# Optimization experiments

Measured on AMD Instinct MI355X. Metric: run time of the kernel, lower is better.

Reference implementation:

```python
import jax, jax.numpy as jnp
from jax import lax
import numpy as np

D_MODEL = 1024
BATCH = 8
SEQ = 2048
DEPTH = 2

GRID_W = 64
CTX_LEN = 256
BRANCH_WIDTH = 512
N_BRANCH = 3
LRU_WIDTH = BRANCH_WIDTH
LRU_BLOCKS = 8
LRU_BLOCK = LRU_WIDTH // LRU_BLOCKS
LRU_C = 8.0
CONV_W = 4
CONV_LEFT = 2
HG_HEADS = 4
HG_DK = 128
HG_DV = BRANCH_WIDTH // HG_HEADS
HG_QK = HG_HEADS * HG_DK
HG_WIDTH = HG_HEADS * HG_DV
HG_CHUNK = 64
NA_HEADS = 8
NA_DH = BRANCH_WIDTH // NA_HEADS
NA_WIDTH = NA_HEADS * NA_DH
WIN_R = 8
WIN_C = 16
ROPE_BASE = 10000.0
MASK_VALUE = -1e30
D_FF = 4 * D_MODEL
EPS = 1e-6
PROJ_SIZES = (LRU_WIDTH, LRU_WIDTH, HG_QK, 2 * HG_QK, HG_WIDTH, HG_WIDTH, 3 * NA_WIDTH, N_BRANCH * D_MODEL)
D_IN = sum(PROJ_SIZES)


F32 = jnp.float32


def rms_norm(x, g):
    x32 = x.astype(F32)
    y = x32 * lax.rsqrt(jnp.mean(jnp.square(x32), axis=-1, keepdims=True) + EPS)
    return (y * g.astype(F32)).astype(x.dtype)


def modulation(cond, w, b):
    m = (jax.nn.silu(cond) @ w + b)[..., None, :]
    return jnp.split(m, 6, axis=-1)


def split_projection(p):
    idx = np.cumsum(PROJ_SIZES)[:-1].tolist()
    return jnp.split(p, idx, axis=-1)


def centred_depthwise_conv(x, w, b):
    T = x.shape[1]
    xp = jnp.pad(x, ((0, 0), (CONV_LEFT, CONV_W - 1 - CONV_LEFT), (0, 0)))
    out = b
    for j in range(CONV_W):
        out = out + xp[:, j:j + T] * w[j]
    return out


def _lin_combine(left, right):
    a_l, b_l = left
    a_r, b_r = right
    return a_l * a_r, a_r * b_l + b_r


def linear_scan(a, b, h0, reverse):
    a_cum, h = lax.associative_scan(_lin_combine, (a, b), reverse=reverse, axis=1)
    if h0 is not None:
        h = h + a_cum * h0[:, None]
    return h


def rglru_branch(x_in, gate_in, conv_w, conv_b, wa, ba, wx, bx, lam, h0):
    B, T, _ = x_in.shape
    xc = centred_depthwise_conv(x_in, conv_w, conv_b).astype(F32)
    xb = xc.reshape(B, T, LRU_BLOCKS, LRU_BLOCK)
    r = jax.nn.sigmoid(jnp.einsum('btni,dnio->dbtno', xb, wa.astype(F32)).reshape(2, B, T, LRU_WIDTH) + ba.astype(F32)[:, None, None])
    i = jax.nn.sigmoid(jnp.einsum('btni,dnio->dbtno', xb, wx.astype(F32)).reshape(2, B, T, LRU_WIDTH) + bx.astype(F32)[:, None, None])
    log_a = -LRU_C * r * jax.nn.softplus(-lam.astype(F32))[:, None, None]
    a = jnp.exp(log_a)
    b = jnp.sqrt(-jnp.expm1(2.0 * log_a)) * (i * xc[None])
    h0f, h0b = (None, None) if h0 is None else (h0[0], h0[1])
    hf = linear_scan(a[0], b[0], h0f, False)
    hb = linear_scan(a[1], b[1], h0b, True)
    y = ((hf + hb) * jax.nn.gelu(gate_in.astype(F32))).astype(x_in.dtype)
    return y, jnp.stack([hf[:, -1], hb[:, 0]])


def gated_linear_chunks(q, k, v, g, s0):
    B, T, H, _ = q.shape
    n = T // HG_CHUNK

    def chunks(t):
        return t.reshape(B, n, HG_CHUNK, H, t.shape[-1]).transpose(1, 0, 3, 2, 4)

    qc, kc, vc = chunks(q), chunks(k), chunks(v)
    bc = jnp.cumsum(chunks(g), axis=3)
    incl = jnp.tril(jnp.ones((HG_CHUNK, HG_CHUNK), dtype=bool))

    def step(S, inp):
        qi, ki, vi, bi = inp
        diff = bi[:, :, :, None, :] - bi[:, :, None, :, :]
        decay = jnp.where(incl[:, :, None], jnp.exp(jnp.minimum(diff, 0.0)), 0.0)
        att = jnp.einsum('bhtd,bhsd,bhtsd->bhts', qi, ki, decay)
        o = att @ vi + jnp.einsum('bhtd,bhde->bhte', qi * jnp.exp(bi), S)
        b_last = bi[:, :, -1:, :]
        S = jnp.exp(b_last[:, :, 0, :, None]) * S + jnp.einsum('bhsd,bhse->bhde', ki * jnp.exp(b_last - bi), vi)
        return S, o

    s_fin, o = lax.scan(step, s0, (qc, kc, vc, bc))
    return o.transpose(1, 0, 3, 2, 4).reshape(B, T, H, -1), s_fin


def hgrn2_direction(q, f_raw, v, lb, s0, reverse):
    f = lb + (1.0 - lb) * jax.nn.sigmoid(f_raw)
    g = jnp.log(f)
    k = 1.0 - f
    if reverse:
        q, k, v, g = (jnp.flip(t, axis=1) for t in (q, k, v, g))
    o, s = gated_linear_chunks(q, k, v, g, s0)
    if reverse:
        o = jnp.flip(o, axis=1)
    return o, s


def hgrn2_branch(q_raw, f_raw, i_raw, og_raw, lb, norm_g, s0):
    B, T, _ = q_raw.shape
    q = jax.nn.silu(q_raw.astype(F32)).reshape(B, T, HG_HEADS, HG_DK)
    f = f_raw.astype(F32).reshape(B, T, 2, HG_HEADS, HG_DK)
    v = i_raw.astype(F32).reshape(B, T, HG_HEADS, HG_DV)
    lbh = lb.reshape(2, HG_HEADS, HG_DK)
    if s0 is None:
        s0 = jnp.zeros((2, B, HG_HEADS, HG_DK, HG_DV), F32)
    o_f, s_f = hgrn2_direction(q, f[:, :, 0], v, lbh[0], s0[0], False)
    o_b, s_b = hgrn2_direction(q, f[:, :, 1], v, lbh[1], s0[1], True)
    o = rms_norm(o_f + o_b, norm_g) * jax.nn.sigmoid(og_raw.astype(F32).reshape(B, T, HG_HEADS, HG_DV))
    return o.reshape(B, T, HG_WIDTH).astype(q_raw.dtype), jnp.stack([s_f, s_b])


def na_heads(qkv, q_g, k_g):
    B, T, _ = qkv.shape
    qkv = qkv.reshape(B, T, 3, NA_HEADS, NA_DH)
    return rms_norm(qkv[:, :, 0], q_g), rms_norm(qkv[:, :, 1], k_g), qkv[:, :, 2]


def axial_rope(x):
    T, dh = x.shape[1], x.shape[-1]
    half = dh // 2
    nf = half // 2
    t = jnp.arange(T)
    inv_freq = ROPE_BASE ** (-jnp.arange(nf, dtype=F32) / nf)

    def rotate(xh, pos):
        ang = pos.astype(F32)[:, None] * inv_freq
        cos = jnp.cos(ang)[None, :, None, :]
        sin = jnp.sin(ang)[None, :, None, :]
        x1 = xh[..., :nf].astype(F32)
        x2 = xh[..., nf:].astype(F32)
        return jnp.concatenate([x1 * cos - x2 * sin, x2 * cos + x1 * sin], axis=-1)

    out = jnp.concatenate([rotate(x[..., :half], t // GRID_W), rotate(x[..., half:], t % GRID_W)], axis=-1)
    return out.astype(x.dtype)


def neighbourhood_attention(q, k, v, q_plain, k_ctx, v_ctx, rpb):
    B, T, H, dh = q.shape
    rows = T // GRID_W
    wr = min(WIN_R, rows)
    scale = dh ** -0.5
    r = jnp.arange(rows)
    key_rows = jnp.clip(r - wr // 2, 0, rows - wr)[:, None] + jnp.arange(wr)
    col = jnp.arange(GRID_W)
    c_start = jnp.clip(col - WIN_C // 2, 0, GRID_W - WIN_C)
    col_ok = (col[None, :] >= c_start[:, None]) & (col[None, :] < c_start[:, None] + WIN_C)
    d_row = key_rows - r[:, None] + (WIN_R - 1)
    d_col = jnp.clip(col[None, :] - col[:, None], -(WIN_C - 1), WIN_C - 1) + (WIN_C - 1)
    bias = rpb.astype(F32)[:, d_row[:, None, :, None], d_col[None, :, None, :]]

    qg = q.reshape(B, rows, GRID_W, H, dh)
    kg = k.reshape(B, rows, GRID_W, H, dh)[:, key_rows]
    vg = v.reshape(B, rows, GRID_W, H, dh)[:, key_rows]
    s_loc = jnp.einsum('brqhd,brwchd->bhrqwc', qg, kg).astype(F32) * scale + bias[None]
    s_loc = jnp.where(col_ok[:, None, :], s_loc, MASK_VALUE)
    s_ctx = jnp.einsum('brqhd,blhd->bhrql', q_plain.reshape(B, rows, GRID_W, H, dh), k_ctx).astype(F32) * scale
    n_loc = wr * GRID_W
    s = jnp.concatenate([s_loc.reshape(B, H, rows, GRID_W, n_loc), s_ctx], axis=-1)
    p = jax.nn.softmax(s, axis=-1).astype(v.dtype)
    p_loc = p[..., :n_loc].reshape(B, H, rows, GRID_W, wr, GRID_W)
    p_ctx = p[..., n_loc:]
    o = jnp.einsum('bhrqwc,brwchd->brqhd', p_loc, vg) + jnp.einsum('bhrql,blhd->brqhd', p_ctx, v_ctx)
    return o.reshape(B, T, H * dh)


def context_attention(q, k, v):
    B, L, H, dh = q.shape
    s = jnp.einsum('bqhd,bkhd->bhqk', q, k).astype(F32) * dh ** -0.5
    p = jax.nn.softmax(s, axis=-1).astype(v.dtype)
    return jnp.einsum('bhqk,bkhd->bqhd', p, v).reshape(B, L, H * dh)


def merge_branches(ya, yb, yc, gate_raw, w_branch, w_out):
    ys = jnp.stack([ya, yb, yc], axis=-2)
    proj = jnp.einsum('btnw,nwd->btnd', ys, w_branch)
    g = jax.nn.sigmoid(gate_raw.reshape(gate_raw.shape[:-1] + (N_BRANCH, D_MODEL)))
    return jnp.sum(g * proj, axis=-2) @ w_out


def sq_relu_ffn(u, w1, w2):
    return jnp.square(jax.nn.relu(u @ w1)) @ w2


def setup_inputs(seed: int = 0) -> dict:
    key = jax.random.key(seed)
    ks = jax.random.split(key, 26)

    def nrm(k, shape, s):
        return jax.random.normal(k, shape, F32) * s

    a0 = jax.random.uniform(ks[15], (DEPTH, 2, LRU_WIDTH), F32, 0.9, 0.999)
    root = a0 ** (1.0 / LRU_C)
    lru_lambda = jnp.log(root) - jnp.log1p(-root)
    return {
        'x': nrm(ks[0], (BATCH, SEQ, D_MODEL), 1.0),
        'c': nrm(ks[1], (BATCH, D_MODEL), 1.0),
        'ctx': nrm(ks[2], (BATCH, CTX_LEN, D_MODEL), 1.0),
        'c_ctx': nrm(ks[3], (D_MODEL,), 1.0),
        'ada_w': nrm(ks[4], (DEPTH, D_MODEL, 6 * D_MODEL), 0.5 * D_MODEL ** -0.5),
        'ada_b': nrm(ks[5], (DEPTH, 6 * D_MODEL), 0.02),
        'norm1_g': 1.0 + nrm(ks[6], (DEPTH, D_MODEL), 0.02),
        'norm2_g': 1.0 + nrm(ks[7], (DEPTH, D_MODEL), 0.02),
        'w_in': nrm(ks[8], (DEPTH, D_MODEL, D_IN), D_MODEL ** -0.5),
        'conv_w': nrm(ks[9], (DEPTH, CONV_W, LRU_WIDTH), CONV_W ** -0.5),
        'conv_b': nrm(ks[10], (DEPTH, LRU_WIDTH), 0.02),
        'lru_wa': nrm(ks[11], (DEPTH, 2, LRU_BLOCKS, LRU_BLOCK, LRU_BLOCK), LRU_BLOCK ** -0.5),
        'lru_ba': nrm(ks[12], (DEPTH, 2, LRU_WIDTH), 0.02),
        'lru_wx': nrm(ks[13], (DEPTH, 2, LRU_BLOCKS, LRU_BLOCK, LRU_BLOCK), LRU_BLOCK ** -0.5),
        'lru_bx': nrm(ks[14], (DEPTH, 2, LRU_WIDTH), 0.02),
        'lru_lambda': lru_lambda,
        'hg_lb_logits': nrm(ks[16], (2, DEPTH, HG_QK), 0.1),
        'hg_norm_g': 1.0 + nrm(ks[17], (DEPTH, HG_DV), 0.02),
        'na_q_norm_g': 1.0 + nrm(ks[18], (DEPTH, NA_DH), 0.02),
        'na_k_norm_g': 1.0 + nrm(ks[19], (DEPTH, NA_DH), 0.02),
        'na_rpb': nrm(ks[20], (DEPTH, NA_HEADS, 2 * WIN_R - 1, 2 * WIN_C - 1), 0.1),
        'w_branch': nrm(ks[21], (DEPTH, N_BRANCH, BRANCH_WIDTH, D_MODEL), BRANCH_WIDTH ** -0.5),
        'w_out': nrm(ks[22], (DEPTH, D_MODEL, D_MODEL), D_MODEL ** -0.5),
        'ffn_w1': nrm(ks[23], (DEPTH, D_MODEL, D_FF), D_MODEL ** -0.5),
        'ffn_w2': nrm(ks[24], (DEPTH, D_FF, D_MODEL), D_FF ** -0.5),
    }


# ... rest of the reference not shown
```

## Files before the change

### kernel.hip

```cpp
#include <hip/hip_runtime.h>
#include <hip/hip_cooperative_groups.h>
#include <stdint.h>
#include <stdio.h>
namespace cg = cooperative_groups;

#define LAS __attribute__((address_space(3)))
typedef unsigned short bf16_t;
typedef short bf16x8 __attribute__((ext_vector_type(8)));
typedef float f32x4 __attribute__((ext_vector_type(4)));
typedef unsigned u32x4 __attribute__((ext_vector_type(4)));
typedef unsigned u32x2 __attribute__((ext_vector_type(2)));

constexpr int DM = 1024, NB = 8, SEQ = 2048, CTXL = 256, NLAT = NB * SEQ, NCTX = NB * CTXL, NTOK = NLAT + NCTX;
constexpr int PW = 5120, DIN = 8192, DFF = 4096;
constexpr int C_AX = 0, C_AG = 512, C_BQ = 1024, C_BF = 1536, C_BI = 2560, C_BO = 3072, C_CQ = 3584, C_CK = 4096, C_CV = 4608;
constexpr int LDS_BYTES = 163840;
constexpr size_t WS_WIN = 0;
constexpr size_t WS_WB = WS_WIN + (size_t)DIN * DM * 2;
constexpr size_t WS_WO = WS_WB + (size_t)3 * DM * 512 * 2;
constexpr size_t WS_W1 = WS_WO + (size_t)DM * DM * 2;
constexpr size_t WS_W2 = WS_W1 + (size_t)DFF * DM * 2;
constexpr size_t WS_U = WS_W2 + (size_t)DM * DFF * 2;
constexpr size_t WS_P = WS_U + (size_t)NTOK * DM * 2;
constexpr size_t WS_HC = WS_P + (size_t)NTOK * PW * 2;
// ... 387 lines not shown
        const float* src = row < NLAT ? hlat + (size_t)row * DM : hctx + (size_t)(row - NLAT) * DM;
        const int mr = row < NLAT ? (row >> 11) : 8;
        const float* md = mod + (size_t)(l * 9 + mr) * 6144 + modoff;
        f32x4 v[4]; float ss = 0.f;
#pragma unroll
        for (int i = 0; i < 4; ++i) { v[i] = *(const f32x4*)(src + i * 256 + lane * 4);
            if (slab != nullptr && row >= NLAT) { const size_t o = (size_t)(row - NLAT) * DM + i * 256 + lane * 4; const f32x4 gg = *(const f32x4*)(slabgate + i * 256 + lane * 4);
                const f32x4 s4 = (*(const f32x4*)(slab + o) + *(const f32x4*)(slab + o + (size_t)NCTX * DM)) + (*(const f32x4*)(slab + o + (size_t)2 * NCTX * DM) + *(const f32x4*)(slab + o + (size_t)3 * NCTX * DM));
                v[i] += gg * s4; if (hwrite != nullptr) *(f32x4*)(hwrite + o) = v[i]; }
            ss += v[i][0] * v[i][0] + v[i][1] * v[i][1] + v[i][2] * v[i][2] + v[i][3] * v[i][3]; }
#pragma unroll
        for (int o = 32; o >= 1; o >>= 1) ss += __shfl_xor(ss, o);
        const float rstd = rsqrtf(ss * (1.0f / 1024.0f) + 1e-6f);
#pragma unroll
        for (int i = 0; i < 4; ++i) { const int cidx = i * 256 + lane * 4; const f32x4 gg = *(const f32x4*)(g + cidx), sh = *(const f32x4*)(md + cidx), scv = *(const f32x4*)(md + 1024 + cidx);
            float o4[4];
#pragma unroll
            for (int j = 0; j < 4; ++j) o4[j] = (v[i][j] * rstd * gg[j]) * (1.0f + scv[j]) + sh[j];
            u32x2 wv; wv.x = pack2(o4[0], o4[1]); wv.y = pack2(o4[2], o4[3]);
            *(u32x2*)(U + (size_t)row * DM + cidx) = wv; }
    }
}
__device__ __forceinline__ void phase_hg_final(const Params& p, int l, int nrows, int wg, int nwg) {
    const int tid = tid_(); const int w = tid >> 6, lane = tid & 63; bf16_t* P = (bf16_t*)(PF(ws) + WS_P);
    const int hd = lane >> 4, e8 = (lane & 15) * 8; const float* png = PF(hg_norm_g);
    float ng[8];
#pragma unroll
    for (int i = 0; i < 8; ++i) ng[i] = png[l * 128 + e8 + i];
    for (int row = wg * 8 + w; row < nrows; row += nwg * 8) {
        bf16_t* rp = P + (size_t)row * PW;
        float a[8], b[8], og[8]; unpack8(*(const u32x4*)(rp + C_BF + hd * 128 + e8), a); unpack8(*(const u32x4*)(rp + C_BF + 512 + hd * 128 + e8), b); unpack8(*(const u32x4*)(rp + C_BO + hd * 128 + e8), og);
        float ss = 0.f;
#pragma unroll
        for (int i = 0; i < 8; ++i) { a[i] += b[i]; ss += a[i] * a[i]; }
        ss += __shfl_xor(ss, 1); ss += __shfl_xor(ss, 2); ss += __shfl_xor(ss, 4); ss += __shfl_xor(ss, 8);
        const float rstd = rsqrtf(ss * (1.0f / 128.0f) + 1e-6f);
        float y[8];
#pragma unroll
        for (int i = 0; i < 8; ++i) y[i] = a[i] * rstd * ng[i] * sigmoidf_(og[i]);
        *(u32x4*)(rp + C_BO + hd * 128 + e8) = pack8(y);
    }
}

__device__ __forceinline__ size_t agg_idx(int b, int gch, int dir, int which, int ch) { return ((((size_t)b * 36 + gch) * 2 + dir) * 2 + which) * 512 + ch; }
__device__ __forceinline__ float gelu_tanh(float x) { const float u = 0.7978845608028654f * (x + 0.044715f * x * x * x); const float th = 1.0f - 2.0f / (1.0f + __expf(2.0f * u)); return 0.5f * x * (1.0f + th); }
__device__ __forceinline__ void lru_tile(const Params& p, int l, LAS unsigned char* lds, int item, int mode, int& staged_nb) {
    LAS bf16_t* Wl = (LAS bf16_t*)lds;
    LAS bf16_t* Xb = Wl + 256 * 72;
    LAS float* Xf = (LAS float*)(lds + 46080);
    LAS float* Av = Xf + 4096;
    LAS float* Bv = Av + 8192;
    bf16_t* P = (bf16_t*)(PF(ws) + WS_P); float* AGG = (float*)(PF(ws) + WS_AGG);
    const int tid = tid_(), w = tid >> 6, lane = tid & 63, l16 = lane & 15, q4 = lane >> 4;
    const int nb = item & 7, rest = item >> 3, gch = rest % 36, b = rest / 36;
    const bool isctx = gch < 4; const int chunk = isctx ? gch : gch - 4, L = isctx ? CTXL : SEQ;
    const size_t seqrow0 = isctx ? (size_t)NLAT + b * CTXL : (size_t)b * SEQ; const int t0 = chunk * 64;
    if (staged_nb != nb) { const float* pwx = PF(lru_wx); const float* pwa = PF(lru_wa);
        for (int e = tid; e < 4 * 64 * 64; e += 512) { const int mat = e >> 12, i = (e >> 6) & 63, c = e & 63; const int dir = mat >> 1, kind = mat & 1;
            const float* W = kind ? pwx : pwa; const float v = W[((size_t)((l * 2 + dir) * 8 + nb) * 64 + i) * 64 + c];
            const int op = dir * 128 + (c >> 4) * 32 + kind * 16 + (c & 15);
            Wl[op * 72 + i] = (bf16_t)f2bf(v); }
        staged_nb = nb;
    }
    {
        const int t = tid >> 3, c8 = (tid & 7) * 8, ch = nb * 64 + c8, tt = t0 + t;
        float a8[8]; const float* pcb = PF(conv_b); const float* pcw = PF(conv_w);
        { const f32x4 b0 = *(const f32x4*)(pcb + l * 512 + ch), b1 = *(const f32x4*)(pcb + l * 512 + ch + 4);
#pragma unroll
          for (int i = 0; i < 4; ++i) { a8[i] = b0[i]; a8[4 + i] = b1[i]; } }
#pragma unroll
        for (int j = 0; j < 4; ++j) { const int ts = tt + j - 2;
            if (ts >= 0 && ts < L) { float xv[8]; unpack8(*(const u32x4*)(P + (seqrow0 + ts) * PW + C_AX + ch), xv);
                const f32x4 w0 = *(const f32x4*)(pcw + (l * 4 + j) * 512 + ch), w1 = *(const f32x4*)(pcw + (l * 4 + j) * 512 + ch + 4);
#pragma unroll
                for (int i = 0; i < 4; ++i) { a8[i] += xv[i] * w0[i]; a8[4 + i] += xv[4 + i] * w1[i]; } } }
#pragma unroll
        for (int i = 0; i < 8; ++i) Xf[t * 64 + c8 + i] = a8[i];
        *(LAS u32x4*)(Xb + t * 72 + c8) = pack8(a8);
    }
    __syncthreads();
    {
        const int dir = w >> 2, c = (w & 3) * 16 + l16, ch = nb * 64 + c;
        f32x4 acc[4][2];
#pragma unroll
        for (int mg = 0; mg < 4; ++mg) { acc[mg][0] = (f32x4){0.f, 0.f, 0.f, 0.f}; acc[mg][1] = (f32x4){0.f, 0.f, 0.f, 0.f}; }
#pragma unroll
        for (int ks = 0; ks < 2; ++ks) {
            const bf16x8 B0 = *(const LAS bf16x8*)(Wl + (w * 32 + l16) * 72 + ks * 32 + q4 * 8), B1 = *(const LAS bf16x8*)(Wl + (w * 32 + 16 + l16) * 72 + ks * 32 + q4 * 8);
#pragma unroll
            for (int mg = 0; mg < 4; ++mg) { const bf16x8 A = *(const LAS bf16x8*)(Xb + (mg * 16 + l16) * 72 + ks * 32 + q4 * 8);
                acc[mg][0] = mfma16(A, B0, acc[mg][0]); acc[mg][1] = mfma16(A, B1, acc[mg][1]); }
        }
        const float ba = PF(lru_ba)[(l * 2 + dir) * 512 + ch], bx = PF(lru_bx)[(l * 2 + dir) * 512 + ch], lam = PF(lru_lambda)[(l * 2 + dir) * 512 + ch];
        const float sp = log1pf(expf(-lam));
#pragma unroll
        for (int mg = 0; mg < 4; ++mg)
#pragma unroll
            for (int j = 0; j < 4; ++j) { const int t = mg * 16 + q4 * 4 + j;
                const float ea = 1.0f + __expf(-(acc[mg][0][j] + ba)), ex = 1.0f + __expf(-(acc[mg][1][j] + bx)); const float inv = __builtin_amdgcn_rcpf(ea * ex);
                const float r = inv * ex, ig = inv * ea;
                const float la = -8.0f * r * sp; const float a = __expf(la); const float x2 = 2.0f * la;
                float om = -x2 * (1.0f + x2 * (0.5f + x2 * (0.16666667f + x2 * (0.041666668f + x2 * 0.0083333338f))));
                if (x2 < -0.35f) om = 1.0f - a * a;
                const float bb = sqrtf(fmaxf(om, 0.f)) * ig * Xf[t * 64 + c];
                Av[(dir * 64 + t) * 64 + c] = a; Bv[(dir * 64 + t) * 64 + c] = bb; }
    }
    __syncthreads();
    {
        LAS float* SegA = Xf;
        LAS float* SegB = Xf + 512;
        const int d2 = tid >> 8, seg = (tid >> 6) & 3, c = tid & 63, ch = nb * 64 + c;
        float av[16], bv[16];
#pragma unroll
        for (int k = 0; k < 16; ++k) { const int s = seg * 16 + k; const int t = d2 ? 63 - s : s; const int ix = (d2 * 64 + t) * 64 + c; av[k] = Av[ix]; bv[k] = Bv[ix]; }
        float h = 0.f, ap = 1.f;
#pragma unroll
        for (int k = 0; k < 16; ++k) { h = av[k] * h + bv[k]; ap *= av[k]; }
        SegA[(d2 * 4 + seg) * 64 + c] = ap; SegB[(d2 * 4 + seg) * 64 + c] = h;
        float hin = 0.f;
        if (mode == 1) {
            const int mypos = d2 == 0 ? gch : (gch < 4 ? 3 - gch : 39 - gch);
            for (int p0 = 0; p0 < mypos; p0 += 6) { float Aa[6], Bb[6];
#pragma unroll
                for (int j = 0; j < 6; ++j) { const int pp = p0 + j; const int g = d2 == 0 ? pp : (pp < 4 ? 3 - pp : 39 - pp); const bool ok = pp < mypos;
                    Aa[j] = ok ? AGG[agg_idx(b, ok ? g : 0, d2, 0, ch)] : 1.0f; Bb[j] = ok ? AGG[agg_idx(b, ok ? g : 0, d2, 1, ch)] : 0.0f; }
#pragma unroll
                for (int j = 0; j < 6; ++j) hin = Aa[j] * hin + Bb[j]; }
        }
        __syncthreads();
        if (mode == 0) {
            if (seg == 3) { float A = 1.f, B = 0.f;
#pragma unroll
                for (int s2 = 0; s2 < 4; ++s2) { const float sa = SegA[(d2 * 4 + s2) * 64 + c], sb2 = SegB[(d2 * 4 + s2) * 64 + c]; B = sa * B + sb2; A *= sa; }
                AGG[agg_idx(b, gch, d2, 0, ch)] = A; AGG[agg_idx(b, gch, d2, 1, ch)] = B; }
        } else {
#pragma unroll
            for (int s2 = 0; s2 < 3; ++s2) if (s2 < seg) hin = SegA[(d2 * 4 + s2) * 64 + c] * hin + SegB[(d2 * 4 + s2) * 64 + c];
            float hh2 = hin;
#pragma unroll
            for (int k = 0; k < 16; ++k) { const int s = seg * 16 + k; const int t = d2 ? 63 - s : s; hh2 = av[k] * hh2 + bv[k]; Bv[(d2 * 64 + t) * 64 + c] = hh2; }
        }
    }
    __syncthreads();
    if (mode == 1) {
        const int t = tid >> 3, c8 = (tid & 7) * 8; bf16_t* gp = P + (seqrow0 + t0 + t) * PW + C_AG + nb * 64 + c8;
        float gt[8]; unpack8(*(const u32x4*)gp, gt); float y[8];
#pragma unroll
        for (int i = 0; i < 8; ++i) y[i] = (Bv[t * 64 + c8 + i] + Bv[(64 + t) * 64 + c8 + i]) * gelu_tanh(gt[i]);
        *(u32x4*)gp = pack8(y);
        __syncthreads();
    }
}

__device__ __forceinline__ void attn_item(const Params& p, int l, LAS unsigned char* lds, int item, int dry = 0) {
    LAS bf16_t* Kt = (LAS bf16_t*)lds;
    LAS bf16_t* Vt = Kt + 2 * 64 * 72;
    LAS float* rpbL = (LAS float*)(lds + 36864);
    LAS float* cosT = rpbL + 960;
    LAS float* sinT = cosT + 1024;
    LAS float* gq = sinT + 1024; LAS float* gk = gq + 64;
    bf16_t* P = (bf16_t*)(PF(ws) + WS_P); const float* rope = (const float*)(PF(ws) + WS_ROPE);
    const int tid = tid_(), w = __builtin_amdgcn_readfirstlane(tid >> 6), lane = tid & 63, l16 = lane & 15, q4 = lane >> 4, hh = w >> 2, qg4 = w & 3;
    const bool isctx = item >= 512;
    int b, hp, nloc, krU; int rq[2], kq0[2]; size_t qrow0[2];
    if (!isctx) { hp = item & 3; const int rp = (item >> 2) & 15; b = item >> 6;
        rq[0] = 2 * rp; rq[1] = 2 * rp + 1; kq0[0] = min(max(rq[0] - 4, 0), 24); kq0[1] = min(max(rq[1] - 4, 0), 24);
        qrow0[0] = (size_t)b * SEQ + rq[0] * 64; qrow0[1] = qrow0[0] + 64; krU = kq0[0]; nloc = kq0[1] + 8 - kq0[0]; }
    else { const int it = item - 512; hp = it & 3; const int qt = (it >> 2) & 1; b = it >> 3; rq[0] = rq[1] = 0; kq0[0] = kq0[1] = 0; krU = 0; nloc = 0;
        qrow0[0] = (size_t)NLAT + b * CTXL + qt * 128; qrow0[1] = qrow0[0] + 64; }
    const int h = hp * 2 + hh;
    const float* prpb = PF(na_rpb);
    for (int i = tid; i < 2 * 465; i += 512) { const int h2 = i / 465, j = i - h2 * 465; rpbL[h2 * 480 + j] = prpb[(size_t)((l * 8 + hp * 2 + h2) * 465) + j]; }
    for (int i = tid; i < 1024; i += 512) { cosT[i] = rope[i]; sinT[i] = rope[1024 + i]; }
    if (tid < 64) { gq[tid] = PF(na_qg)[l * 64 + tid]; gk[tid] = PF(na_kg)[l * 64 + tid]; }
    __syncthreads();
    const int qc = qg4 * 16 + l16;
    const int glo = qg4 < 2 ? 0 : qg4 - 1, ghi = qg4 == 0 ? 1 : (qg4 == 3 ? 3 : qg4 + 1);
    int bidx[4][4]; unsigned mbits = 0u;
    { const int cs0 = min(max(qc - 8, 0), 48);
#pragma unroll
      for (int g = 0; g < 4; ++g)
#pragma unroll
          for (int j = 0; j < 4; ++j) { const int kc = g * 16 + q4 * 4 + j; bidx[g][j] = hh * 480 + min(max(kc - qc, -15), 15) + 15; if (kc < cs0 || kc >= cs0 + 16) mbits |= 1u << (g * 4 + j); } }
    bf16x8 qpl[2][2], qrt[2][2];
#pragma unroll
    for (int qi = 0; qi < 2; ++qi) {
        const bf16_t* qp = P + (qrow0[qi] + qc) * PW + C_CQ + h * 64;
        float xq[16]; unpack8(*(const u32x4*)(qp + q4 * 8), xq); unpack8(*(const u32x4*)(qp + 32 + q4 * 8), xq + 8);
        float ss = 0.f;
#pragma unroll
        for (int i = 0; i < 16; ++i) ss += xq[i] * xq[i];
        ss += __shfl_xor(ss, 16); ss += __shfl_xor(ss, 32);
        const float rs = rsqrtf(ss * (1.0f / 64.0f) + 1e-6f) * 0.125f;
#pragma unroll
        for (int i = 0; i < 8; ++i) { xq[i] *= rs * gq[q4 * 8 + i]; xq[8 + i] *= rs * gq[32 + q4 * 8 + i]; }
        qpl[qi][0] = as_bf16x8(pack8(xq)); qpl[qi][1] = as_bf16x8(pack8(xq + 8));
        float xr[16];
#pragma unroll
        for (int ks = 0; ks < 2; ++ks) { const int pos = ks == 0 ? rq[qi] : qc;
#pragma unroll
            for (int jj = 0; jj < 8; ++jj) { const int fi = (q4 & 1) * 8 + jj; const float cs = cosT[pos * 16 + fi], sn = sinT[pos * 16 + fi]; const float xv = xq[ks * 8 + jj]; const float pr = __shfl_xor(xv, 32);
                xr[ks * 8 + jj] = (q4 < 2) ? (xv * cs - pr * sn) : (xv * cs + pr * sn); } }
        qrt[qi][0] = as_bf16x8(pack8(xr)); qrt[qi][1] = as_bf16x8(pack8(xr + 8));
    }
    f32x4 O[2][4];
#pragma unroll
    for (int qi = 0; qi < 2; ++qi)
#pragma unroll
        for (int i = 0; i < 4; ++i) O[qi][i] = (f32x4){0.f, 0.f, 0.f, 0.f};
    float mrun[2] = {-1e30f, -1e30f}, lsum[2] = {0.f, 0.f};
    const int pf_hh2 = tid >> 8, pf_h2 = hp * 2 + pf_hh2, pf_key = (tid & 255) >> 2, pf_seg = tid & 3, pf_vseg = (tid & 255) >> 6, pf_vkey = tid & 63;
    u32x4 pk0, pk1, pv0, pv1;
    { const size_t r0 = nloc ? (size_t)b * SEQ + krU * 64 : (size_t)NLAT + b * CTXL;
      const bf16_t* kp = P + (r0 + pf_key) * PW + C_CK + pf_h2 * 64 + pf_seg * 16; pk0 = *(const u32x4*)kp; pk1 = *(const u32x4*)(kp + 8);
      const bf16_t* vp = P + (r0 + pf_vkey) * PW + C_CV + pf_h2 * 64 + pf_vseg * 16; pv0 = *(const u32x4*)vp; pv1 = *(const u32x4*)(vp + 8); }
    const int ntot = nloc + 4; int Tn = 0;
#pragma unroll
    for (int ph = 0; ph < 2; ++ph) {
    const bool loc = (ph == 0); const int ntile = loc ? nloc : 4;
    for (int kt = 0; kt < ntile; ++kt) {
        const int kr = krU + kt; ++Tn;
        {
            const int hh2 = pf_hh2, key = pf_key, seg = pf_seg;
            float xk[16]; unpack8(pk0, xk); unpack8(pk1, xk + 8);
            float ss = 0.f;
#pragma unroll
            for (int i = 0; i < 16; ++i) ss += xk[i] * xk[i];
            ss += __shfl_xor(ss, 1); ss += __shfl_xor(ss, 2);
            const float rs = rsqrtf(ss * (1.0f / 64.0f) + 1e-6f);
#pragma unroll
            for (int i = 0; i < 16; ++i) xk[i] *= rs * gk[seg * 16 + i];
            if (loc) { const int pos = seg < 2 ? kr : key;
#pragma unroll
                for (int i = 0; i < 16; ++i) { const float pr = __shfl_xor(xk[i], 1); const float cs = cosT[pos * 16 + i], sn = sinT[pos * 16 + i]; xk[i] = (seg & 1) ? (xk[i] * cs + pr * sn) : (xk[i] * cs - pr * sn); } }
            LAS bf16_t* kd = Kt + (hh2 * 64 + key) * 72 + seg * 16;
            *(LAS u32x4*)kd = pack8(xk); *(LAS u32x4*)(kd + 8) = pack8(xk + 8);
        }
        {
            const int hh2 = pf_hh2, seg = pf_vseg, key = pf_vkey;
            const u32x4 a = pv0, c = pv1;
            LAS bf16_t* vd = Vt + (hh2 * 64 + seg * 16) * 72 + key;
            vd[0 * 72] = (bf16_t)(a.x & 0xffff); vd[1 * 72] = (bf16_t)(a.x >> 16); vd[2 * 72] = (bf16_t)(a.y & 0xffff); vd[3 * 72] = (bf16_t)(a.y >> 16);
            vd[4 * 72] = (bf16_t)(a.z & 0xffff); vd[5 * 72] = (bf16_t)(a.z >> 16); vd[6 * 72] = (bf16_t)(a.w & 0xffff); vd[7 * 72] = (bf16_t)(a.w >> 16);
            vd[8 * 72] = (bf16_t)(c.x & 0xffff); vd[9 * 72] = (bf16_t)(c.x >> 16); vd[10 * 72] = (bf16_t)(c.y & 0xffff); vd[11 * 72] = (bf16_t)(c.y >> 16);
            vd[12 * 72] = (bf16_t)(c.z & 0xffff); vd[13 * 72] = (bf16_t)(c.z >> 16); vd[14 * 72] = (bf16_t)(c.w & 0xffff); vd[15 * 72] = (bf16_t)(c.w >> 16);
        }
        if (Tn < ntot) { const size_t r0 = (Tn < nloc) ? (size_t)b * SEQ + (krU + Tn) * 64 : (size_t)NLAT + b * CTXL + (Tn - nloc) * 64;
            const bf16_t* kp = P + (r0 + pf_key) * PW + C_CK + pf_h2 * 64 + pf_seg * 16; pk0 = *(const u32x4*)kp; pk1 = *(const u32x4*)(kp + 8);
            const bf16_t* vp = P + (r0 + pf_vkey) * PW + C_CV + pf_h2 * 64 + pf_vseg * 16; pv0 = *(const u32x4*)vp; pv1 = *(const u32x4*)(vp + 8); }
        __syncthreads();
#pragma unroll
        for (int qi = 0; qi < 2; ++qi) {
            if (loc && (kr < kq0[qi] || kr >= kq0[qi] + 8)) continue;
            f32x4 st[4];
#pragma unroll
            for (int g = 0; g < 4; ++g) { const bool use = !loc || (g >= glo && g <= ghi);
                st[g] = (f32x4){0.f, 0.f, 0.f, 0.f};
                if (use) {
#pragma unroll
                    for (int ks = 0; ks < 2; ++ks) st[g] = mfma16(*(const LAS bf16x8*)(Kt + (hh * 64 + g * 16 + l16) * 72 + ks * 32 + q4 * 8), loc ? qrt[qi][ks] : qpl[qi][ks], st[g]);
                    if (loc) { const int dr31 = (kr - rq[qi] + 7) * 31;
#pragma unroll
                        for (int j = 0; j < 4; ++j) { const float sv = st[g][j] + rpbL[bidx[g][j] + dr31]; st[g][j] = ((mbits >> (g * 4 + j)) & 1u) ? -1e30f : sv; } }
                } else st[g] = (f32x4){-1e30f, -1e30f, -1e30f, -1e30f};
            }
            float tmax = -1e30f;
#pragma unroll
            for (int g = 0; g < 4; ++g)
#pragma unroll
                for (int j = 0; j < 4; ++j) tmax = fmaxf(tmax, st[g][j]);
            tmax = fmaxf(tmax, __shfl_xor(tmax, 16)); tmax = fmaxf(tmax, __shfl_xor(tmax, 32));
            const float mnew = fmaxf(mrun[qi], tmax); const float alpha = __expf(mrun[qi] - mnew); mrun[qi] = mnew;
            float psum = 0.f;
#pragma unroll
            for (int g = 0; g < 4; ++g) { const bool use = !loc || (g >= glo && g <= ghi);
                if (use) {
#pragma unroll
                    for (int j = 0; j < 4; ++j) { const float pv = __expf(st[g][j] - mnew); st[g][j] = pv; psum += pv; }
                } else st[g] = (f32x4){0.f, 0.f, 0.f, 0.f}; }
            lsum[qi] = lsum[qi] * alpha + psum;
#pragma unroll
            for (int i = 0; i < 4; ++i) O[qi][i] *= alpha;
            bf16x8 pb[2];
#pragma unroll
            for (int ks = 0; ks < 2; ++ks) { u32x4 wv; wv.x = pack2(st[2 * ks][0], st[2 * ks][1]); wv.y = pack2(st[2 * ks][2], st[2 * ks][3]); wv.z = pack2(st[2 * ks + 1][0], st[2 * ks + 1][1]); wv.w = pack2(st[2 * ks + 1][2], st[2 * ks + 1][3]); pb[ks] = as_bf16x8(wv); }
#pragma unroll
            for (int ks = 0; ks < 2; ++ks) if (!loc || (2 * ks + 1 >= glo && 2 * ks <= ghi))
#pragma unroll
                for (int dg = 0; dg < 4; ++dg) { const LAS bf16_t* vr = Vt + (hh * 64 + dg * 16 + l16) * 72 + ks * 32 + q4 * 4;
                    const u32x2 lo = *(const LAS u32x2*)vr, hi = *(const LAS u32x2*)(vr + 16); u32x4 av; av.x = lo.x; av.y = lo.y; av.z = hi.x; av.w = hi.y;
                    O[qi][dg] = mfma16(as_bf16x8(av), pb[ks], O[qi][dg]); }
        }
        __syncthreads();
    }
    }
#pragma unroll
    for (int qi = 0; qi < 2; ++qi) {
        float ls = lsum[qi]; ls += __shfl_xor(ls, 16); ls += __shfl_xor(ls, 32);
        const float inv = 1.0f / ls;
        bf16_t* op = dry ? ((bf16_t*)(PF(ws) + WS_DUMMY) + (size_t)(blockIdx.x & 63) * 16384 + (size_t)((qi * 8 + w) * 16 + l16) * 64) : (P + (qrow0[qi] + qc) * PW + C_CQ + h * 64);
#pragma unroll
        for (int dg = 0; dg < 4; ++dg) { u32x2 wv; wv.x = pack2(O[qi][dg][0] * inv, O[qi][dg][1] * inv); wv.y = pack2(O[qi][dg][2] * inv, O[qi][dg][3] * inv); *(u32x2*)(op + dg * 16 + q4 * 4) = wv; }
    }
    __syncthreads();
}

__device__ __forceinline__ void hgrn_stage(const bf16_t* P, LAS unsigned char* lds, int w, int lane, size_t row0, int dir, int h) {
#pragma unroll
    for (int i = 0; i < 2; ++i) { const int blk = i * 8 + w; const int t = blk * 4 + (lane >> 4); const bf16_t* rp = P + (row0 + (dir ? 63 - t : t)) * PW + (lane & 15) * 8;
        __builtin_amdgcn_global_load_lds((const unsigned*)(rp + C_BQ + h * 128), (LAS unsigned*)(lds + 118784 + blk * 1024), 16, 0, 0);
        __builtin_amdgcn_global_load_lds((const unsigned*)(rp + C_BF + dir * 512 + h * 128), (LAS unsigned*)(lds + 135168 + blk * 1024), 16, 0, 0); }
}
__device__ __forceinline__ void hgrn_chain(const Params& p, int l, LAS unsigned char* lds, int chain, int dry = 0) {
    LAS bf16_t* Q0 = (LAS bf16_t*)lds;
    LAS bf16_t* KP = (LAS bf16_t*)(lds + 17408);
    LAS bf16_t* SB = (LAS bf16_t*)(lds + 34816);
    LAS bf16_t* KDT = (LAS bf16_t*)(lds + 69632);
    LAS bf16_t* VT = (LAS bf16_t*)(lds + 88064);
    LAS bf16_t* ATT = (LAS bf16_t*)(lds + 106496);
    LAS float* TOT = (LAS float*)(lds + 115712);
    LAS float* DD = (LAS float*)(lds + 117760);
    const LAS bf16_t* SQ = (const LAS bf16_t*)(lds + 118784);
    const LAS bf16_t* SF = (const LAS bf16_t*)(lds + 135168);
    bf16_t* P = (bf16_t*)(PF(ws) + WS_P);
    const int tid = tid_(), w = __builtin_amdgcn_readfirstlane(tid >> 6), lane = tid & 63, l16 = lane & 15, q4 = lane >> 4;
    const int dir = chain & 1, h = (chain >> 1) & 3, b = chain >> 3;
    const int d = tid & 127, sb = tid >> 7;
    float lbv = 0.f;
    if (l > 0) { const float x0 = PF(hg_lb)[(dir * 2 + 0) * 512 + h * 128 + d], x1 = PF(hg_lb)[(dir * 2 + 1) * 512 + h * 128 + d]; lbv = 1.0f / (1.0f + expf(x0 - x1)); }
    for (int i = tid; i < 64 * 72 / 2; i += 512) ((LAS unsigned*)ATT)[i] = 0u;
    f32x4 S[8];
#pragma unroll
    for (int i = 0; i < 8; ++i) S[i] = (f32x4){0.f, 0.f, 0.f, 0.f};
    { const int gch0 = dir == 0 ? 0 : 3; hgrn_stage(P, lds, w, lane, (size_t)NLAT + b * CTXL + gch0 * 64, dir, h); }
    asm volatile("s_waitcnt vmcnt(0)" ::: "memory");
    __syncthreads();
    for (int ci = 0; ci < 36; ++ci) {
        const int gch = dir == 0 ? ci : (ci < 4 ? 3 - ci : 39 - ci);
        const bool isctx = gch < 4; const int chunk = isctx ? gch : gch - 4;
        const size_t row0 = isctx ? (size_t)NLAT + b * CTXL + chunk * 64 : (size_t)b * SEQ + chunk * 64;
        float bl[16], qv[16], kv[16]; float run = 0.f;
        {
            unsigned vraw[16];
#pragma unroll
            for (int ii = 0; ii < 16; ++ii) { const int t = sb * 16 + ii; vraw[ii] = P[(row0 + (dir ? 63 - t : t)) * PW + C_BI + h * 128 + d]; }
#pragma unroll
            for (int eg = 0; eg < 8; ++eg) { u32x2 wv; wv.x = pack2(S[eg][0], S[eg][1]); wv.y = pack2(S[eg][2], S[eg][3]); *(LAS u32x2*)(SB + (eg * 16 + l16) * 136 + w * 16 + q4 * 4) = wv; }
#pragma unroll
            for (int ii = 0; ii < 16; ++ii) { const int t = sb * 16 + ii;
                const float fr = bf2f(SF[t * 128 + d]), qr = bf2f(SQ[t * 128 + d]);
                const float sg = 1.0f / (1.0f + __expf(-fr)); const float f = lbv + (1.0f - lbv) * sg; run += __logf(f); bl[ii] = run; kv[ii] = 1.0f - f; qv[ii] = qr / (1.0f + __expf(-qr)); }
            TOT[sb * 128 + d] = run;
            u32x4 v0, v1; v0.x = vraw[0] | (vraw[1] << 16); v0.y = vraw[2] | (vraw[3] << 16); v0.z = vraw[4] | (vraw[5] << 16); v0.w = vraw[6] | (vraw[7] << 16);
            v1.x = vraw[8] | (vraw[9] << 16); v1.y = vraw[10] | (vraw[11] << 16); v1.z = vraw[12] | (vraw[13] << 16); v1.w = vraw[14] | (vraw[15] << 16);
            *(LAS u32x4*)(VT + d * 72 + sb * 16) = v0; *(LAS u32x4*)(VT + d * 72 + sb * 16 + 8) = v1;
        }
        __syncthreads();
        if (ci < 35) { const int cn = ci + 1; const int gn = dir == 0 ? cn : (cn < 4 ? 3 - cn : 39 - cn); const bool cx = gn < 4; const int ck = cx ? gn : gn - 4;
            hgrn_stage(P, lds, w, lane, cx ? (size_t)NLAT + b * CTXL + ck * 64 : (size_t)b * SEQ + ck * 64, dir, h); }
        {
            const float t0 = TOT[d], t1 = TOT[128 + d], t2 = TOT[256 + d], t3 = TOT[384 + d];
            const float Bs1 = t0, Bs2 = t0 + t1, Bs3 = Bs2 + t2, total = Bs3 + t3;
            const float Bsb = sb == 0 ? 0.f : (sb == 1 ? Bs1 : (sb == 2 ? Bs2 : Bs3));
            const float eB = __expf(Bsb), eT = __expf(total);
            float kd[16];
#pragma unroll
            for (int ii = 0; ii < 16; ++ii) { const float e0 = __expf(bl[ii]); Q0[(sb * 16 + ii) * 136 + d] = (bf16_t)pack2(qv[ii] * e0 * eB, 0.f);
                const float kp = kv[ii] * __expf(fminf(-(Bsb + bl[ii]), 80.f)); KP[(sb * 16 + ii) * 136 + d] = (bf16_t)pack2(kp, 0.f); kd[ii] = kp * eT; }
            *(LAS u32x4*)(KDT + d * 72 + sb * 16) = pack8(kd); *(LAS u32x4*)(KDT + d * 72 + sb * 16 + 8) = pack8(kd + 8);
            if (sb == 0) DD[d] = eT;
        }
        __syncthreads();
#pragma unroll
        for (int k2 = 0; k2 < 2; ++k2) { const int idx = w + 8 * k2;
            if (idx < 10) { const int i = idx < 1 ? 0 : (idx < 3 ? 1 : (idx < 6 ? 2 : 3)); const int j = idx - i * (i + 1) / 2;
                f32x4 sc = (f32x4){0.f, 0.f, 0.f, 0.f};
                const LAS bf16_t* qb = Q0 + (i * 16 + l16) * 136 + q4 * 8; const LAS bf16_t* kb = KP + (j * 16 + l16) * 136 + q4 * 8;
#pragma unroll
                for (int ks = 0; ks < 4; ++ks) sc = mfma16(*(const LAS bf16x8*)(qb + ks * 32), *(const LAS bf16x8*)(kb + ks * 32), sc);
#pragma unroll
                for (int jj = 0; jj < 4; ++jj) { const float v = (i == j && l16 > q4 * 4 + jj) ? 0.f : sc[jj]; ATT[(i * 16 + q4 * 4 + jj) * 72 + j * 16 + l16] = (bf16_t)pack2(v, 0.f); } } }
        __syncthreads();
        {
            bf16x8 SBf[4], VTf[2];
#pragma unroll
            for (int ks = 0; ks < 4; ++ks) SBf[ks] = *(const LAS bf16x8*)(SB + (w * 16 + l16) * 136 + ks * 32 + q4 * 8);
#pragma unroll
            for (int ks = 0; ks < 2; ++ks) VTf[ks] = *(const LAS bf16x8*)(VT + (w * 16 + l16) * 72 + ks * 32 + q4 * 8);
#pragma unroll
            for (int i = 0; i < 4; ++i) { f32x4 oa = (f32x4){0.f, 0.f, 0.f, 0.f};
#pragma unroll
                for (int ks = 0; ks < 4; ++ks) oa = mfma16(SBf[ks], *(const LAS bf16x8*)(Q0 + (i * 16 + l16) * 136 + ks * 32 + q4 * 8), oa);
#pragma unroll
                for (int ks = 0; ks < 2; ++ks) oa = mfma16(VTf[ks], *(const LAS bf16x8*)(ATT + (i * 16 + l16) * 72 + ks * 32 + q4 * 8), oa);
                const int t = i * 16 + l16; u32x2 wv; wv.x = pack2(oa[0], oa[1]); wv.y = pack2(oa[2], oa[3]);
                bf16_t* od = dry ? ((bf16_t*)(PF(ws) + WS_DUMMY) + (size_t)chain * 8192 + t * 128 + w * 16 + q4 * 4) : (P + (row0 + (dir ? 63 - t : t)) * PW + C_BF + dir * 512 + h * 128 + w * 16 + q4 * 4);
                *(u32x2*)od = wv; }
        }
        {
            const f32x4 dd = *(const LAS f32x4*)(DD + w * 16 + q4 * 4);
#pragma unroll
            for (int eg = 0; eg < 8; ++eg) S[eg] *= dd;
#pragma unroll
            for (int ks = 0; ks < 2; ++ks) { const bf16x8 A = *(const LAS bf16x8*)(KDT + (w * 16 + l16) * 72 + ks * 32 + q4 * 8);
#pragma unroll
                for (int eg = 0; eg < 8; ++eg) S[eg] = mfma16(A, *(const LAS bf16x8*)(VT + (eg * 16 + l16) * 72 + ks * 32 + q4 * 8), S[eg]); }
        }
        asm volatile("s_waitcnt vmcnt(0)" ::: "memory");
        __syncthreads();
    }
}

__global__ void __launch_bounds__(512, 2) fwd_megakernel(Params p) {
    extern __shared__ __attribute__((aligned(16))) unsigned char lds_raw[];
    LAS unsigned char* lds = (LAS unsigned char*)lds_raw;
    cg::grid_group grid = cg::this_grid();
    volatile LAS unsigned* xst = (volatile LAS unsigned*)(lds + LDS_BYTES - 16);
    if (threadIdx.x == 0) { xst[0] = 0u; xst[1] = 0u; xst[2] = 0u; xst[3] = 0u; }
    __syncthreads();
    const XcdBarrier xbar = xcd_barrier_post((unsigned*)(PF(ws) + WS_BAR), xst);
    const int G = gridDim.x, c = blockIdx.x;

    phase_mod(p, lds); __syncthreads();
    phase_rope(p);
    phase_convert(p, 0, lds);
    grid.sync();
#define WSP(T, off) ((T*)(PF(ws) + (off)))
    for (int l = 0; l < 2; ++l) {
        const bool lastl = (l == 1);
        const int Mrest = lastl ? NLAT : NTOK;
        if (l > 0) phase_convert(p, l, lds);
        phase_norm(p, l, l == 0 ? PF(x) : PF(out), l == 0 ? PF(ctx) : WSP(const float, WS_HC), PF(norm1_g) + l * DM, 0, NTOK,
                   (l > 0 && G == 256) ? (const float*)(PF(ws) + WS_P + (size_t)NTOK * DFF * 2) : nullptr, WSP(const float, WS_MOD) + (size_t)((l > 0 ? l - 1 : 0) * 9 + 8) * 6144 + 5120);
        xcd_barrier(xbar);

        { pg8::Gemm g{WSP(bf16_t, WS_U), WSP(bf16_t, WS_WIN), DM, DM, DM}; pg8::Sched S; S.init(NTOK, PW, G, c, DM, DM); pg8::EpiStore<0> E{WSP(bf16_t, WS_P), PW}; pg8::gemm_phase(lds, g, S, E); }
        xcd_barrier(xbar);
        if (c < 64) { hgrn_chain(p, l, lds, c); sub_barrier((unsigned*)(PF(ws) + WS_BAR) + 3520 + 64 * (2 * l), 64u); phase_hg_final(p, l, NTOK, c, 64); }
        else { const int cc = c - 64, GG = G - 64; const int nA = lastl ? 512 : 576;
            for (int it = cc; it < nA; it += GG) attn_item(p, l, lds, it);
            int staged = -1;
            for (int it = cc; it < 2304; it += GG) lru_tile(p, l, lds, it, 0, staged);
            sub_barrier((unsigned*)(PF(ws) + WS_BAR) + 3520 + 64 * (2 * l + 1), (unsigned)GG);
            for (int it = cc; it < 2304; it += GG) lru_tile(p, l, lds, it, 1, staged); }
        xcd_barrier(xbar);
        { pg8::Gemm g{WSP(bf16_t, WS_U), WSP(bf16_t, WS_WIN) + (size_t)PW * DM, DM, DM, DM}; pg8::Sched S; S.init(Mrest, 3072, G, c, DM, DM); pg8::EpiStore<1> E{WSP(bf16_t, WS_P), PW}; pg8::gemm_phase(lds, g, S, E); }
        xcd_barrier(xbar);
// ... 44 lines not shown
```

Measured before the change: 2.462 ms.

## Double-buffer K/V tiles in neighbourhood attention to drop one barrier per tile

Attention K/V staging now uses two LDS buffers, so the next tile is normalised, rotated and written while the current tile is computed. This leaves one __syncthreads per tile instead of two. The per-lane rpb index table is replaced by on-the-fly index arithmetic to cut register pressure. The trade-off is doubled LDS use for K/V (rpb moves to a higher offset) and extra address math in the inner loop.

```diff
diff --git a/kernel.hip b/kernel.hip
--- a/kernel.hip
+++ b/kernel.hip
@@ -563,10 +563,10 @@
     }
 }
 
+template <bool B> struct BoolC { static constexpr bool value = B; };
 __device__ __forceinline__ void attn_item(const Params& p, int l, LAS unsigned char* lds, int item, int dry = 0) {
     LAS bf16_t* Kt = (LAS bf16_t*)lds;
-    LAS bf16_t* Vt = Kt + 2 * 64 * 72;
-    LAS float* rpbL = (LAS float*)(lds + 36864);
+    LAS float* rpbL = (LAS float*)(lds + 73728);
     LAS float* cosT = rpbL + 960;
     LAS float* sinT = cosT + 1024;
     LAS float* gq = sinT + 1024; LAS float* gk = gq + 64;
@@ -587,12 +587,12 @@
     __syncthreads();
     const int qc = qg4 * 16 + l16;
     const int glo = qg4 < 2 ? 0 : qg4 - 1, ghi = qg4 == 0 ? 1 : (qg4 == 3 ? 3 : qg4 + 1);
-    int bidx[4][4]; unsigned mbits = 0u;
+    unsigned mbits = 0u; const int bbase = q4 * 4 - qc;
     { const int cs0 = min(max(qc - 8, 0), 48);
 #pragma unroll
       for (int g = 0; g < 4; ++g)
 #pragma unroll
-          for (int j = 0; j < 4; ++j) { const int kc = g * 16 + q4 * 4 + j; bidx[g][j] = hh * 480 + min(max(kc - qc, -15), 15) + 15; if (kc < cs0 || kc >= cs0 + 16) mbits |= 1u << (g * 4 + j); } }
+          for (int j = 0; j < 4; ++j) { const int kc = g * 16 + q4 * 4 + j; if (kc < cs0 || kc >= cs0 + 16) mbits |= 1u << (g * 4 + j); } }
     bf16x8 qpl[2][2], qrt[2][2];
 #pragma unroll
     for (int qi = 0; qi < 2; ++qi) {
@@ -625,12 +625,10 @@
     { const size_t r0 = nloc ? (size_t)b * SEQ + krU * 64 : (size_t)NLAT + b * CTXL;
       const bf16_t* kp = P + (r0 + pf_key) * PW + C_CK + pf_h2 * 64 + pf_seg * 16; pk0 = *(const u32x4*)kp; pk1 = *(const u32x4*)(kp + 8);
       const bf16_t* vp = P + (r0 + pf_vkey) * PW + C_CV + pf_h2 * 64 + pf_vseg * 16; pv0 = *(const u32x4*)vp; pv1 = *(const u32x4*)(vp + 8); }
-    const int ntot = nloc + 4; int Tn = 0;
-#pragma unroll
-    for (int ph = 0; ph < 2; ++ph) {
-    const bool loc = (ph == 0); const int ntile = loc ? nloc : 4;
-    for (int kt = 0; kt < ntile; ++kt) {
-        const int kr = krU + kt; ++Tn;
+    const int ntot = nloc + 4;
+    auto stage = [&](int T, int buf) {
+        const bool sloc = T < nloc; const int kr = krU + T;
+        LAS bf16_t* KtB = Kt + buf * (4 * 64 * 72); LAS bf16_t* VtB = KtB + 2 * 64 * 72;
         {
             const int hh2 = pf_hh2, key = pf_key, seg = pf_seg;
             float xk[16]; unpack8(pk0, xk); unpack8(pk1, xk + 8);
@@ -641,25 +639,28 @@
             const float rs = rsqrtf(ss * (1.0f / 64.0f) + 1e-6f);
 #pragma unroll
             for (int i = 0; i < 16; ++i) xk[i] *= rs * gk[seg * 16 + i];
-            if (loc) { const int pos = seg < 2 ? kr : key;
+            if (sloc) { const int pos = seg < 2 ? kr : key;
 #pragma unroll
                 for (int i = 0; i < 16; ++i) { const float pr = __shfl_xor(xk[i], 1); const float cs = cosT[pos * 16 + i], sn = sinT[pos * 16 + i]; xk[i] = (seg & 1) ? (xk[i] * cs + pr * sn) : (xk[i] * cs - pr * sn); } }
-            LAS bf16_t* kd = Kt + (hh2 * 64 + key) * 72 + seg * 16;
+            LAS bf16_t* kd = KtB + (hh2 * 64 + key) * 72 + seg * 16;
             *(LAS u32x4*)kd = pack8(xk); *(LAS u32x4*)(kd + 8) = pack8(xk + 8);
         }
         {
             const int hh2 = pf_hh2, seg = pf_vseg, key = pf_vkey;
             const u32x4 a = pv0, c = pv1;
-            LAS bf16_t* vd = Vt + (hh2 * 64 + seg * 16) * 72 + key;
+            LAS bf16_t* vd = VtB + (hh2 * 64 + seg * 16) * 72 + key;
             vd[0 * 72] = (bf16_t)(a.x & 0xffff); vd[1 * 72] = (bf16_t)(a.x >> 16); vd[2 * 72] = (bf16_t)(a.y & 0xffff); vd[3 * 72] = (bf16_t)(a.y >> 16);
             vd[4 * 72] = (bf16_t)(a.z & 0xffff); vd[5 * 72] = (bf16_t)(a.z >> 16); vd[6 * 72] = (bf16_t)(a.w & 0xffff); vd[7 * 72] = (bf16_t)(a.w >> 16);
             vd[8 * 72] = (bf16_t)(c.x & 0xffff); vd[9 * 72] = (bf16_t)(c.x >> 16); vd[10 * 72] = (bf16_t)(c.y & 0xffff); vd[11 * 72] = (bf16_t)(c.y >> 16);
             vd[12 * 72] = (bf16_t)(c.z & 0xffff); vd[13 * 72] = (bf16_t)(c.z >> 16); vd[14 * 72] = (bf16_t)(c.w & 0xffff); vd[15 * 72] = (bf16_t)(c.w >> 16);
         }
-        if (Tn < ntot) { const size_t r0 = (Tn < nloc) ? (size_t)b * SEQ + (krU + Tn) * 64 : (size_t)NLAT + b * CTXL + (Tn - nloc) * 64;
+        { const int Tn = T + 1; if (Tn < ntot) { const size_t r0 = (Tn < nloc) ? (size_t)b * SEQ + (krU + Tn) * 64 : (size_t)NLAT + b * CTXL + (Tn - nloc) * 64;
             const bf16_t* kp = P + (r0 + pf_key) * PW + C_CK + pf_h2 * 64 + pf_seg * 16; pk0 = *(const u32x4*)kp; pk1 = *(const u32x4*)(kp + 8);
-            const bf16_t* vp = P + (r0 + pf_vkey) * PW + C_CV + pf_h2 * 64 + pf_vseg * 16; pv0 = *(const u32x4*)vp; pv1 = *(const u32x4*)(vp + 8); }
-        __syncthreads();
+            const bf16_t* vp = P + (r0 + pf_vkey) * PW + C_CV + pf_h2 * 64 + pf_vseg * 16; pv0 = *(const u32x4*)vp; pv1 = *(const u32x4*)(vp + 8); } }
+    };
+    auto compute = [&](auto LOC, int T, int buf) {
+        constexpr bool loc = decltype(LOC)::value; const int kr = krU + T;
+        const LAS bf16_t* KtB = Kt + buf * (4 * 64 * 72); const LAS bf16_t* VtB = KtB + 2 * 64 * 72;
 #pragma unroll
         for (int qi = 0; qi < 2; ++qi) {
             if (loc && (kr < kq0[qi] || kr >= kq0[qi] + 8)) continue;
@@ -669,10 +670,10 @@
                 st[g] = (f32x4){0.f, 0.f, 0.f, 0.f};
                 if (use) {
 #pragma unroll
-                    for (int ks = 0; ks < 2; ++ks) st[g] = mfma16(*(const LAS bf16x8*)(Kt + (hh * 64 + g * 16 + l16) * 72 + ks * 32 + q4 * 8), loc ? qrt[qi][ks] : qpl[qi][ks], st[g]);
+                    for (int ks = 0; ks < 2; ++ks) st[g] = mfma16(*(const LAS bf16x8*)(KtB + (hh * 64 + g * 16 + l16) * 72 + ks * 32 + q4 * 8), loc ? qrt[qi][ks] : qpl[qi][ks], st[g]);
                     if (loc) { const int dr31 = (kr - rq[qi] + 7) * 31;
 #pragma unroll
-                        for (int j = 0; j < 4; ++j) { const float sv = st[g][j] + rpbL[bidx[g][j] + dr31]; st[g][j] = ((mbits >> (g * 4 + j)) & 1u) ? -1e30f : sv; } }
+                        for (int j = 0; j < 4; ++j) { const float sv = st[g][j] + rpbL[hh * 480 + min(max(bbase + g * 16 + j, -15), 15) + 15 + dr31]; st[g][j] = ((mbits >> (g * 4 + j)) & 1u) ? -1e30f : sv; } }
                 } else st[g] = (f32x4){-1e30f, -1e30f, -1e30f, -1e30f};
             }
             float tmax = -1e30f;
@@ -698,12 +699,22 @@
 #pragma unroll
             for (int ks = 0; ks < 2; ++ks) if (!loc || (2 * ks + 1 >= glo && 2 * ks <= ghi))
 #pragma unroll
-                for (int dg = 0; dg < 4; ++dg) { const LAS bf16_t* vr = Vt + (hh * 64 + dg * 16 + l16) * 72 + ks * 32 + q4 * 4;
+                for (int dg = 0; dg < 4; ++dg) { const LAS bf16_t* vr = VtB + (hh * 64 + dg * 16 + l16) * 72 + ks * 32 + q4 * 4;
                     const u32x2 lo = *(const LAS u32x2*)vr, hi = *(const LAS u32x2*)(vr + 16); u32x4 av; av.x = lo.x; av.y = lo.y; av.z = hi.x; av.w = hi.y;
                     O[qi][dg] = mfma16(as_bf16x8(av), pb[ks], O[qi][dg]); }
         }
+    };
+    stage(0, 0);
+    __syncthreads();
+    for (int T = 0; T < nloc; ++T) {
+        stage(T + 1, (T + 1) & 1);
+        compute(BoolC<true>{}, T, T & 1);
         __syncthreads();
     }
+    for (int T = nloc; T < ntot; ++T) {
+        if (T + 1 < ntot) stage(T + 1, (T + 1) & 1);
+        compute(BoolC<false>{}, T, T & 1);
+        __syncthreads();
     }
 #pragma unroll
     for (int qi = 0; qi < 2; ++qi) {
```

After: 2.447 ms. No clear change (-0.6%).
